# Kernel tuning notes

Hardware: AMD Instinct MI355X
Metric: run time of the kernel (lower is better)

The kernel has to match this reference:

```python
import numpy as np
import jax
import jax.numpy as jnp
from jax import lax


D_MODEL = 1024
BATCH = 8
SEQ = 2048
DEPTH = 2

HEAD_DIM = 64
A_HEADS = D_MODEL // (4 * HEAD_DIM)
IDX_HEADS = 4
IDX_DIM = 64
DSA_TOPK = 256
B_HEADS = D_MODEL // (2 * HEAD_DIM)
B_WIDTH = B_HEADS * HEAD_DIM
DECAY_LORA = 64
AAA_LORA = 64
GATE_LORA = 128
GN_EPS = 64e-5
C_HEADS = D_MODEL // (4 * HEAD_DIM)
CMP_LEN = 32
CMP_STRIDE = 16
CMP_HID = 256
SEL_LEN = 64
SEL_TOPN = 16
WIN = 512
Q_BLOCK = 128
ROPE_THETA = 10000.0
NORM_EPS = 1e-6
NEG = -1e30
MIX_WIDTH = A_HEADS * HEAD_DIM + B_WIDTH + C_HEADS * HEAD_DIM
A_COLS = (A_HEADS * HEAD_DIM, HEAD_DIM, HEAD_DIM, IDX_HEADS * IDX_DIM, IDX_DIM, IDX_HEADS)
B_COLS = (B_WIDTH, B_WIDTH, B_WIDTH, DECAY_LORA, AAA_LORA, GATE_LORA)
C_COLS = (C_HEADS * HEAD_DIM, 6 * HEAD_DIM, 3 * C_HEADS)
IN_COLS = sum(A_COLS) + sum(B_COLS) + sum(C_COLS)
FFN_HIDDEN = ((8 * D_MODEL // 3 + 255) // 256) * 256


def rms_norm(x, g, eps=NORM_EPS):
    xf = x.astype(jnp.float32)
    y = xf * lax.rsqrt(jnp.mean(xf * xf, axis=-1, keepdims=True) + eps)
    return (y * g.astype(jnp.float32)).astype(x.dtype)


def rope(x, pos):
    half = x.shape[-1] // 2
    inv = ROPE_THETA ** (-jnp.arange(half, dtype=jnp.float32) / half)
    ang = pos.astype(jnp.float32)[..., None] * inv
    cos, sin = jnp.cos(ang), jnp.sin(ang)
    xf = x.astype(jnp.float32)
    x1, x2 = xf[..., :half], xf[..., half:]
    return jnp.concatenate([x1 * cos - x2 * sin, x2 * cos + x1 * sin], axis=-1).astype(x.dtype)


def split_cols(z, sizes):
    return jnp.split(z, np.cumsum(sizes)[:-1].tolist(), axis=-1)


def attend(q, k, v, valid):
    s = jnp.einsum('bqhd,bqkd->bqhk', q, k, preferred_element_type=jnp.float32) * HEAD_DIM ** -0.5
    s = jnp.where(valid[:, :, None, :], s, -jnp.inf)
    p = jax.nn.softmax(s, axis=-1).astype(v.dtype)
    return jnp.einsum('bqhk,bqkd->bqhd', p, v)


def dsa_mixer(q, k, v, iq, ik, iw, q_g, k_g):
    B, T = q.shape[:2]
    pos = jnp.arange(T)
    q = rope(rms_norm(q, q_g), pos[:, None])
    k = rope(rms_norm(k, k_g), pos)
    iq = rope(iq, pos[:, None]).astype(jnp.float32)
    ik = rope(ik, pos).astype(jnp.float32)
    iw = iw.astype(jnp.float32)
    topk = min(DSA_TOPK, T // 4)

    def block(i):
        t0 = i * Q_BLOCK
        tq = t0 + jnp.arange(Q_BLOCK)
        qb = lax.dynamic_slice_in_dim(q, t0, Q_BLOCK, axis=1)
        iqb = lax.dynamic_slice_in_dim(iq, t0, Q_BLOCK, axis=1)
        iwb = lax.dynamic_slice_in_dim(iw, t0, Q_BLOCK, axis=1)
        score = jnp.einsum('bqh,bqhs->bqs', iwb,
                           jax.nn.relu(jnp.einsum('bqhd,bsd->bqhs', iqb, ik)))
        score = jnp.where(pos[None, None, :] <= tq[None, :, None], score, -jnp.inf)
        _, idx = lax.top_k(score, topk)
        ks = jax.vmap(lambda kb, ib: kb[ib])(k, idx)
        vs = jax.vmap(lambda vb, ib: vb[ib])(v, idx)
        return attend(qb, ks, vs, idx <= tq[None, :, None])

    o = lax.map(block, jnp.arange(T // Q_BLOCK))
    return jnp.moveaxis(o, 0, 1).reshape(B, T, A_HEADS * HEAD_DIM)


def rwkv7_mixer(zb, mu, w0, w2, a0, a2, g2, k_k, k_a, r_k, ln_w, ln_b):
    B, T, _ = zb.shape
    f32 = jnp.float32
    z_prev = jnp.pad(zb, ((0, 0), (1, 0), (0, 0)))[:, :-1]
    z = zb + (z_prev - zb) * mu
    r, k, v, wd, ad, gd = split_cols(z, B_COLS)
    w_log = -jax.nn.softplus(-(w0 + jnp.tanh(wd) @ w2).astype(f32)) - 0.5
    decay = jnp.exp(-jnp.exp(w_log))
    a = jax.nn.sigmoid((a0 + ad @ a2).astype(f32))
    g = jax.nn.sigmoid(gd) @ g2
    hs = lambda t: t.reshape(B, T, B_HEADS, HEAD_DIM)
    kk = hs((k * k_k).astype(f32))
    kk = kk / jnp.maximum(jnp.linalg.norm(kk, axis=-1, keepdims=True), 1e-12)
    k = hs(k.astype(f32) * (1.0 + (a - 1.0) * k_a))
    r, v, a, decay = hs(r.astype(f32)), hs(v.astype(f32)), hs(a), hs(decay)

    def step(S, inp):
        r_t, w_t, k_t, v_t, kk_t, a_t = inp
        sa = jnp.einsum('bhij,bhj->bhi', S, kk_t)
        S = (S * w_t[:, :, None, :] - sa[..., None] * (kk_t * a_t)[:, :, None, :]
             + v_t[..., None] * k_t[:, :, None, :])
        return S, jnp.einsum('bhij,bhj->bhi', S, r_t)

    xs = tuple(jnp.moveaxis(t, 1, 0) for t in (r, decay, k, v, kk, a))
    S0 = jnp.zeros((B, B_HEADS, HEAD_DIM, HEAD_DIM), f32)
    _, y = lax.scan(step, S0, xs)
    y = jnp.moveaxis(y, 0, 1)
    mean = jnp.mean(y, axis=-1, keepdims=True)
    var = jnp.mean((y - mean) ** 2, axis=-1, keepdims=True)
    y = ((y - mean) * lax.rsqrt(var + GN_EPS)).reshape(B, T, B_WIDTH) * ln_w + ln_b
    bonus = jnp.sum(r * k * r_k, axis=-1, keepdims=True) * v
    y = (y + bonus.reshape(B, T, B_WIDTH)) * g
    return y.astype(zb.dtype)


def nsa_mixer(q, kc, vc, ks, vs, kw, vw, gates, q_g, k_g, pe, w1, w2):
    B, T = q.shape[:2]
    f32 = jnp.float32
    pos = jnp.arange(T)
    scale = HEAD_DIM ** -0.5
    q = rope(rms_norm(q, q_g), pos[:, None])
    n_cmp = (T - CMP_LEN) // CMP_STRIDE + 1
    starts = np.arange(n_cmp) * CMP_STRIDE
    end_pos = starts + CMP_LEN - 1
    blk_idx = starts[:, None] + np.arange(CMP_LEN)[None, :]

    def compress(x, j):
        blk = x[:, blk_idx] + pe[j]
        h = jax.nn.gelu(blk.reshape(B, n_cmp, CMP_LEN * HEAD_DIM) @ w1[j])
        return h @ w2[j]

    k_cmp = rope(rms_norm(compress(kc, 0), k_g), jnp.asarray(end_pos))
    v_cmp = compress(vc, 1)
    s = jnp.einsum('bthd,bnd->bhtn', q, k_cmp, preferred_element_type=f32) * scale
    cmp_valid = jnp.asarray(end_pos)[None, :] <= pos[:, None]
    p = jax.nn.softmax(jnp.where(cmp_valid, s, NEG), axis=-1) * cmp_valid
    o_cmp = jnp.einsum('bhtn,bnd->bthd', p.astype(vc.dtype), v_cmp)
    n_blk = T // SEL_LEN
    sel_start = np.arange(n_blk) * SEL_LEN
    overlap = ((starts[:, None] <= sel_start[None, :] + SEL_LEN - 1)
               & (end_pos[:, None] >= sel_start[None, :])).astype(np.float32)
    imp = jnp.einsum('bhtn,nj->btj', p, jnp.asarray(overlap))
    blk = jnp.arange(n_blk)
    cur = pos // SEL_LEN
    admissible = blk[None, :] * SEL_LEN <= pos[:, None]
    forced = (blk[None, :] == 0) | (blk[None, :] == cur[:, None]) | (blk[None, :] == cur[:, None] - 1)
    imp = jnp.where(admissible, jnp.where(forced, jnp.inf, imp), -jnp.inf)
    top_n = min(SEL_TOPN, n_blk)
    _, sel = lax.top_k(imp, top_n)
    ks = rope(rms_norm(ks, k_g), pos)
    kw = rope(rms_norm(kw, k_g), pos)
    ks_blk = ks.reshape(B, n_blk, SEL_LEN, HEAD_DIM)
    vs_blk = vs.reshape(B, n_blk, SEL_LEN, HEAD_DIM)
    kw_pad = jnp.pad(kw, ((0, 0), (WIN, 0), (0, 0)))
    vw_pad = jnp.pad(vw, ((0, 0), (WIN, 0), (0, 0)))
    in_blk = jnp.arange(SEL_LEN)

    def block(i):
        t0 = i * Q_BLOCK
        tq = t0 + jnp.arange(Q_BLOCK)
        qb = lax.dynamic_slice_in_dim(q, t0, Q_BLOCK, axis=1)
        selb = lax.dynamic_slice_in_dim(sel, t0, Q_BLOCK, axis=1)
        kg = jax.vmap(lambda kb, ib: kb[ib])(ks_blk, selb).reshape(B, Q_BLOCK, top_n * SEL_LEN, HEAD_DIM)
        vg = jax.vmap(lambda vb, ib: vb[ib])(vs_blk, selb).reshape(B, Q_BLOCK, top_n * SEL_LEN, HEAD_DIM)
        kpos = (selb[..., None] * SEL_LEN + in_blk).reshape(B, Q_BLOCK, top_n * SEL_LEN)
        o_slc = attend(qb, kg, vg, kpos <= tq[None, :, None])
        kwb = lax.dynamic_slice_in_dim(kw_pad, t0, WIN + Q_BLOCK, axis=1)
        vwb = lax.dynamic_slice_in_dim(vw_pad, t0, WIN + Q_BLOCK, axis=1)
        wpos = t0 - WIN + jnp.arange(WIN + Q_BLOCK)
        wvalid = ((wpos[None, :] <= tq[:, None]) & (wpos[None, :] > tq[:, None] - WIN)
                  & (wpos[None, :] >= 0))
        sw = jnp.einsum('bqhd,bkd->bqhk', qb, kwb, preferred_element_type=f32) * scale
        sw = jnp.where(wvalid[None, :, None, :], sw, -jnp.inf)
        o_win = jnp.einsum('bqhk,bkd->bqhd', jax.nn.softmax(sw, axis=-1).astype(vwb.dtype), vwb)
        return o_slc, o_win

    o_slc, o_win = lax.map(block, jnp.arange(T // Q_BLOCK))
    unblock = lambda o: jnp.moveaxis(o, 0, 1).reshape(B, T, C_HEADS, HEAD_DIM)
    g = jax.nn.sigmoid(gates.astype(f32)).reshape(B, T, C_HEADS, 3)
    o = g[..., 0:1] * o_cmp + g[..., 1:2] * unblock(o_slc) + g[..., 2:3] * unblock(o_win)
    return o.reshape(B, T, C_HEADS * HEAD_DIM).astype(q.dtype)


def setup_inputs(seed: int = 0) -> dict:
    key = jax.random.key(seed)
    ks = iter(jax.random.split(key, 32))
    nrm = lambda shape, s: jax.random.normal(next(ks), shape, jnp.float32) * s
    L, D = DEPTH, D_MODEL
    return {
        'x': nrm((BATCH, SEQ, D), 1.0),
        'c': nrm((BATCH, D), 1.0),
        'ada_w': nrm((L, D, 6 * D), 0.5 * D ** -0.5),
        'ada_b': nrm((L, 6 * D), 0.01),
        'norm1_g': 1.0 + nrm((L, D), 0.02),
        'w_in': nrm((L, D, IN_COLS), D ** -0.5),
        'dsa_q_g': 1.0 + nrm((L, HEAD_DIM), 0.02),
        'dsa_k_g': 1.0 + nrm((L, HEAD_DIM), 0.02),
        'rwkv_mu': jax.random.uniform(next(ks), (L, sum(B_COLS)), jnp.float32),
        'rwkv_w0': nrm((L, B_WIDTH), 0.5),
        'rwkv_w2': nrm((L, DECAY_LORA, B_WIDTH), DECAY_LORA ** -0.5),
        'rwkv_a0': nrm((L, B_WIDTH), 0.1),
        'rwkv_a2': nrm((L, AAA_LORA, B_WIDTH), AAA_LORA ** -0.5),
        'rwkv_g2': nrm((L, GATE_LORA, B_WIDTH), GATE_LORA ** -0.5),
        'rwkv_k_k': 0.85 + nrm((L, B_WIDTH), 0.05),
        'rwkv_k_a': 1.0 + nrm((L, B_WIDTH), 0.05),
        'rwkv_r_k': nrm((L, B_HEADS, HEAD_DIM), 0.1),
        'rwkv_ln_w': 1.0 + nrm((L, B_WIDTH), 0.02),
        'rwkv_ln_b': nrm((L, B_WIDTH), 0.01),
        'nsa_q_g': 1.0 + nrm((L, HEAD_DIM), 0.02),
        'nsa_k_g': 1.0 + nrm((L, HEAD_DIM), 0.02),
        'nsa_pe': nrm((L, 2, CMP_LEN, HEAD_DIM), 0.02),
        'nsa_w1': nrm((L, 2, CMP_LEN * HEAD_DIM, CMP_HID), (CMP_LEN * HEAD_DIM) ** -0.5),
        'nsa_w2': nrm((L, 2, CMP_HID, HEAD_DIM), CMP_HID ** -0.5),
        'w_out': nrm((L, MIX_WIDTH, D), MIX_WIDTH ** -0.5),
        'norm2_g': 1.0 + nrm((L, D), 0.02),
        'ffn_wi': nrm((L, D, 2 * FFN_HIDDEN), D ** -0.5),
# ... rest of the reference not shown
```

## Files before the change

kernel.hip:

```cpp
#include <hip/hip_runtime.h>
#include <hip/hip_cooperative_groups.h>
#include <cstdio>
#include <cstdint>
namespace cg = cooperative_groups;

typedef _Float16 h16;
typedef _Float16 half8 __attribute__((ext_vector_type(8)));
typedef _Float16 half4 __attribute__((ext_vector_type(4)));
typedef float f32x4 __attribute__((ext_vector_type(4)));
typedef float f32x16 __attribute__((ext_vector_type(16)));
#define LAS __attribute__((address_space(3)))
#define DI __device__ __forceinline__

constexpr int D = 1024, NB = 8, T = 2048, M = NB * T, FF = 2816, DEPTH = 2;
constexpr int ZC = 3328;
constexpr int C_QA = 0, C_KA = 256, C_VA = 320, C_IQ = 384, C_IK = 640, C_IW = 704;
constexpr int C_R = 768, C_K = 1280, C_V = 1792, C_WD = 2304;
constexpr int C_QC = 2560, C_KC = 2816, C_VC = 2880, C_KS = 2944, C_VS = 3008, C_KW = 3072, C_VW = 3136, C_GC = 3200;
constexpr int NTHREADS = 512;
constexpr int LDS_BYTES = 139264;

constexpr size_t MiB = 1u << 20;
constexpr size_t WS_CTL = 0;
constexpr size_t WS_PTRS = 60 * 1024;
constexpr size_t WS_MOD = 64 * 1024;
constexpr size_t WS_CBIAS = 512 * 1024;
constexpr size_t WS_KCMP = 1 * MiB;
constexpr size_t WS_VCMPT = 1 * MiB + 128 * 1024;
constexpr size_t WS_HID = 2 * MiB;
constexpr size_t WS_KA = 4 * MiB, WS_IK = 6 * MiB, WS_KS = 8 * MiB, WS_KW = 10 * MiB;
constexpr size_t WS_VAT = 12 * MiB, WS_VST = 14 * MiB, WS_VWT = 16 * MiB;
constexpr size_t WS_DMASK = 18 * MiB;
constexpr size_t WS_WIN = 22 * MiB;
constexpr size_t WS_WOUT = WS_WIN + 6656 * 1024;
constexpr size_t WS_WI = WS_WOUT + 2 * MiB;
constexpr size_t WS_WO = WS_WI + 11 * MiB;
constexpr size_t WS_W1 = WS_WO + 5632 * 1024;
constexpr size_t WS_WL = WS_W1 + 2 * MiB;
constexpr size_t WS_ACT = 50 * MiB;
constexpr size_t WS_L16 = WS_ACT, WS_KC = WS_ACT + 8 * MiB, WS_VC = WS_ACT + 12 * MiB;
constexpr size_t WS_DEC = 82 * MiB, WS_A = 98 * MiB, WS_G = 114 * MiB;
constexpr size_t WS_Z = 130 * MiB;
constexpr size_t WS_END = 234 * MiB;
static_assert(WS_WL + 768 * 1024 <= WS_ACT, "weights fit");

struct Params { const float* in[28]; float* out; unsigned char* ws; };
enum { I_X = 0, I_C, I_ADAW, I_ADAB, I_N1G, I_WIN, I_DQG, I_DKG, I_MU, I_W0, I_W2, I_A0, I_A2, I_G2, I_KK, I_KA, I_RK, I_LNW, I_LNB,
       I_NQG, I_NKG, I_PE, I_NW1, I_NW2, I_WOUT, I_N2G, I_FWI, I_FWO };

template <int CTRL> DI float dpp_f(float x) { return __builtin_bit_cast(float, __builtin_amdgcn_update_dpp(0, __builtin_bit_cast(int, x), CTRL, 0xF, 0xF, true)); }
DI float quad_sum(float x) { x += dpp_f<0xB1>(x); x += dpp_f<0x4E>(x); return x; }
DI float red8(float x) { x += dpp_f<0xB1>(x); x += dpp_f<0x4E>(x); x += dpp_f<0x141>(x); return x; }
DI float red16(float x) { x += __shfl_xor(x, 1); x += __shfl_xor(x, 2); x += __shfl_xor(x, 4); x += __shfl_xor(x, 8); return x; }
DI float wave_sum(float x) { for (int o = 1; o < 64; o <<= 1) x += __shfl_xor(x, o); return x; }
DI float rcpf_(float x) { return __builtin_amdgcn_rcpf(x); }
DI float rsqf_(float x) { return __builtin_amdgcn_rsqf(x); }
DI float sigmoidf_(float x) { return rcpf_(1.f + __expf(-x)); }
DI int crow(int i, int h) { return (i & 3) + 8 * (i >> 2) + 4 * h; }
#define WSYNC() asm volatile("s_waitcnt lgkmcnt(0)" ::: "memory")
#define MFMA32(a, b, c) __builtin_amdgcn_mfma_f32_32x32x16_f16((a), (b), (c), 0, 0, 0)

template <class Tp> DI Tp* launder_ptr(Tp* p) {
    unsigned lo = (unsigned)(uintptr_t)p, hi = (unsigned)((uintptr_t)p >> 32); asm volatile("" : "+v"(lo), "+v"(hi));
    lo = __builtin_amdgcn_readfirstlane(lo); hi = __builtin_amdgcn_readfirstlane(hi); return (Tp*)(((uintptr_t)hi << 32) | lo); }
DI int lane_id() { return (int)__builtin_amdgcn_mbcnt_hi(~0u, __builtin_amdgcn_mbcnt_lo(~0u, 0u)); }
__shared__ int s_item;
DI int next_item(unsigned* ctr, int tid) {
    __syncthreads();
    if (tid == 0) s_item = (int)atomicAdd(ctr, 1u);
    __syncthreads();
    return s_item;
}

constexpr int BK = 64, HALF = 128, HT = HALF * BK;
DI void stage_rc(int b, int& R, int& C) { int st = b / 1024, sb = b % 1024, swz = sb ^ (((sb >> 9) & 1) << 5); R = (st >> 1) * 16 + swz / 64; C = (st & 1) * 32 + (swz % 64) / 2; }

template <class Epi>
DI void gemm_unit(int tid_in, const h16* __restrict__ A, int lda, const h16* __restrict__ Bt, int ldb, int K, int brow, int bcol, h16* shm, const Epi& epi) {
#define SA(b, h) (shm + ((b) * 2 + (h)) * HT)
#define SB(b, h) (shm + (4 + (b) * 2 + (h)) * HT)
#define STAGE_A(P, br, kt) do { const char* _g = (const char*)(A + ((long)(br) * lda + (long)(kt) * BK)); \
    __builtin_amdgcn_global_load_lds((const unsigned*)(_g + oa0), (LAS unsigned*)((char*)(P) + tidx * 16), 16, 0, 0); \
    __builtin_amdgcn_global_load_lds((const unsigned*)(_g + (size_t)lda * 128 + oa0), (LAS unsigned*)((char*)(P) + tidx * 16 + 8192), 16, 0, 0); } while (0)
#define STAGE_B(P, br, kt) do { const char* _g = (const char*)(Bt + ((long)(br) * ldb + (long)(kt) * BK)); \
    __builtin_amdgcn_global_load_lds((const unsigned*)(_g + ob0), (LAS unsigned*)((char*)(P) + tidx * 16), 16, 0, 0); \
    __builtin_amdgcn_global_load_lds((const unsigned*)(_g + (size_t)ldb * 128 + ob0), (LAS unsigned*)((char*)(P) + tidx * 16 + 8192), 16, 0, 0); } while (0)
#define LDA(dst, b, h) _Pragma("unroll") for (int m = 0; m < 4; ++m) _Pragma("unroll") for (int k = 0; k < 2; ++k) dst[m][k] = *reinterpret_cast<const half8*>((char*)SA(b, h) + la + (m * 2 + k) * 1024)
#define LDB(dst, b, h) _Pragma("unroll") for (int n = 0; n < 2; ++n) _Pragma("unroll") for (int k = 0; k < 2; ++k) dst[n][k] = *reinterpret_cast<const half8*>((char*)SB(b, h) + lb + (n * 2 + k) * 1024)
#define MMA(ai, bj, At_, Bt_) do { __builtin_amdgcn_s_setprio(1); \
    _Pragma("unroll") for (int m = 0; m < 4; ++m) _Pragma("unroll") for (int n = 0; n < 2; ++n) _Pragma("unroll") for (int k = 0; k < 2; ++k) \
        acc[ai][bj][m][n] = __builtin_amdgcn_mfma_f32_16x16x32_f16(Bt_[n][k], At_[m][k], acc[ai][bj][m][n], 0, 0, 0); \
    __builtin_amdgcn_s_setprio(0); } while (0)
#define WAIT_V(n) asm volatile("s_waitcnt vmcnt(" #n ")" ::: "memory")
#define WAIT_L(n) asm volatile("s_waitcnt lgkmcnt(" #n ")" ::: "memory")
#define BAR __builtin_amdgcn_s_barrier()
#define SCHED __builtin_amdgcn_sched_barrier(0)
    int tidx = tid_in; asm volatile("" : "+v"(tidx));
    const int wid = tidx >> 6, lane = tidx & 63, wr = wid >> 2, wc = wid & 3, fr = lane & 15, fq = lane >> 4;
    const int lpart = ((fr * 64 + fq * 16) ^ ((fr >> 3) << 5));
    const int la = wr * 8192 + lpart, lb = wc * 4096 + lpart;
    unsigned oa0, ob0;
    { int _r, _c; stage_rc(tidx * 16, _r, _c); oa0 = (unsigned)(_r * lda + _c) * 2u; ob0 = (unsigned)(_r * ldb + _c) * 2u; }
    f32x4 acc[2][2][4][2] = {};
    half8 At[4][2], B0[2][2], B1[2][2];
    const int nt = K / BK;
    STAGE_B(SB(0, 0), bcol, 0); STAGE_A(SA(0, 0), brow, 0);
    STAGE_B(SB(0, 1), bcol + HALF, 0); STAGE_A(SA(0, 1), brow + HALF, 0);
    if (wr == 1) BAR;
    WAIT_V(4); BAR;
    STAGE_B(SB(1, 0), bcol, 1); STAGE_A(SA(1, 0), brow, 1); STAGE_B(SB(1, 1), bcol + HALF, 1);
    WAIT_V(6); BAR;
    for (int t = 0; t < nt - 2; t += 2) {
        LDB(B0, 0, 0); SCHED; LDA(At, 0, 0); STAGE_A(SA(1, 1), brow + HALF, t + 1);
        WAIT_L(8); BAR; WAIT_L(0); MMA(0, 0, At, B0); BAR; SCHED;
        LDB(B1, 0, 1); STAGE_B(SB(0, 0), bcol, t + 2);
        BAR; WAIT_L(0); MMA(0, 1, At, B1); BAR;
        LDA(At, 0, 1); STAGE_A(SA(0, 0), brow, t + 2);
        BAR; WAIT_L(0); MMA(1, 0, At, B0); BAR; SCHED;
        STAGE_B(SB(0, 1), bcol + HALF, t + 2);
        WAIT_V(6); BAR; MMA(1, 1, At, B1); BAR;
        LDB(B0, 1, 0); SCHED; LDA(At, 1, 0); STAGE_A(SA(0, 1), brow + HALF, t + 2);
        WAIT_L(8); BAR; WAIT_L(0); MMA(0, 0, At, B0); BAR; SCHED;
        LDB(B1, 1, 1); STAGE_B(SB(1, 0), bcol, t + 3);
        BAR; WAIT_L(0); MMA(0, 1, At, B1); BAR;
        LDA(At, 1, 1); STAGE_A(SA(1, 0), brow, t + 3);
        BAR; WAIT_L(0); MMA(1, 0, At, B0); BAR; SCHED;
        STAGE_B(SB(1, 1), bcol + HALF, t + 3);
        WAIT_V(6); BAR; MMA(1, 1, At, B1); BAR;
    }
    { LDB(B0, 0, 0); LDA(At, 0, 0); STAGE_A(SA(1, 1), brow + HALF, nt - 1);
      BAR; WAIT_L(0); MMA(0, 0, At, B0); BAR;
      LDB(B1, 0, 1); BAR; WAIT_L(0); MMA(0, 1, At, B1); BAR;
      LDA(At, 0, 1); WAIT_V(4); BAR; WAIT_L(0); MMA(1, 0, At, B0); MMA(1, 1, At, B1); BAR; }
    { LDB(B0, 1, 0); LDA(At, 1, 0); WAIT_V(2); BAR; WAIT_L(0); MMA(0, 0, At, B0); BAR;
      LDB(B1, 1, 1); WAIT_V(0); BAR; WAIT_L(0); MMA(0, 1, At, B1); BAR;
      LDA(At, 1, 1); BAR; WAIT_L(0); MMA(1, 0, At, B0); MMA(1, 1, At, B1); BAR; }
    if (wr == 0) BAR;
    epi(acc, brow + wr * 64 + fr, bcol + wc * 32 + fq * 4);
    __syncthreads();
}
DI bool unit_order(int L, int nM, int nN, int& pm, int& pn) {
    const int nwg = nM * nN; if (L >= nwg) return false;
    int wgid = L; { const int q = nwg / 8, r = nwg % 8, xcd = wgid % 8, off = wgid / 8; wgid = (xcd < r ? xcd * (q + 1) : r * (q + 1) + (xcd - r) * q) + off; }
    const int nig = 8 * nN, gid = wgid / nig, fm = gid * 8, gsz = (nM - fm) < 8 ? (nM - fm) : 8;
    pm = fm + ((wgid % nig) % gsz); pn = (wgid % nig) / gsz; return true;
}
typedef f32x4 Acc[2][2][4][2];
#define EPI_LOOP _Pragma("unroll") for (int ai = 0; ai < 2; ++ai) _Pragma("unroll") for (int bj = 0; bj < 2; ++bj) _Pragma("unroll") for (int m = 0; m < 4; ++m) _Pragma("unroll") for (int n = 0; n < 2; ++n)
struct EpiZ { h16* z; int ld;
    DI void operator()(Acc& acc, int r0, int c0) const { EPI_LOOP { const int row = r0 + ai * 128 + m * 16, col = c0 + bj * 128 + n * 16;
        half4 v; _Pragma("unroll") for (int j = 0; j < 4; ++j) v[j] = (h16)acc[ai][bj][m][n][j]; *(half4*)(z + (size_t)row * ld + col) = v; } } };
struct EpiLora { h16 *dec, *a, *g; const float *w0, *a0;
    DI void operator()(Acc& acc, int r0, int c0) const { EPI_LOOP { const int row = r0 + ai * 128 + m * 16, col = c0 + bj * 128 + n * 16; half4 v;
        if (col < 512) { _Pragma("unroll") for (int j = 0; j < 4; ++j) { const float lw = w0[col + j] + acc[ai][bj][m][n][j]; v[j] = (h16)__expf(-0.60653066f * sigmoidf_(lw)); } *(half4*)(dec + (size_t)row * 512 + col) = v; }
        else if (col < 1024) { _Pragma("unroll") for (int j = 0; j < 4; ++j) v[j] = (h16)sigmoidf_(a0[col - 512 + j] + acc[ai][bj][m][n][j]); *(half4*)(a + (size_t)row * 512 + col - 512) = v; }
        else { _Pragma("unroll") for (int j = 0; j < 4; ++j) v[j] = (h16)acc[ai][bj][m][n][j]; *(half4*)(g + (size_t)row * 512 + col - 1024) = v; } } } };
struct EpiCmp { h16* hid; const float* bias;
    DI void operator()(Acc& acc, int r0, int c0) const { EPI_LOOP { const int row = r0 + ai * 128 + m * 16, col = c0 + bj * 128 + n * 16; half4 v;
        _Pragma("unroll") for (int j = 0; j < 4; ++j) { const float x = acc[ai][bj][m][n][j] + bias[col + j]; const float u = 0.7978845608f * (x + 0.044715f * x * x * x);
            const float th = 1.f - 2.f * rcpf_(1.f + __expf(2.f * u)); v[j] = (h16)(0.5f * x * (1.f + th)); }
        *(half4*)(hid + (size_t)row * 256 + col) = v; } } };
struct EpiRes { const float* xin; float* xout; const float* gate;
    DI void operator()(Acc& acc, int r0, int c0) const { EPI_LOOP { const int row = r0 + ai * 128 + m * 16, col = c0 + bj * 128 + n * 16;
        const f32x4 xi = *(const f32x4*)(xin + (size_t)row * D + col); const f32x4 gg = *(const f32x4*)(gate + (size_t)(row >> 11) * 6144 + col);
        f32x4 o; _Pragma("unroll") for (int j = 0; j < 4; ++j) o[j] = xi[j] + gg[j] * acc[ai][bj][m][n][j]; *(f32x4*)(xout + (size_t)row * D + col) = o; } } };
struct EpiSwiglu { h16* hid;
    DI void operator()(Acc& acc, int r0, int c0) const { _Pragma("unroll") for (int ai = 0; ai < 2; ++ai) _Pragma("unroll") for (int m = 0; m < 4; ++m) _Pragma("unroll") for (int n = 0; n < 2; ++n) {
        const int row = r0 + ai * 128 + m * 16; const int tcol = c0 & 255, pn = c0 >> 8; const int col = pn * 128 + tcol + n * 16; half4 v;
        _Pragma("unroll") for (int j = 0; j < 4; ++j) { const float gt = acc[ai][0][m][n][j], up = acc[ai][1][m][n][j]; v[j] = (h16)(gt * sigmoidf_(gt) * up); }
        *(half4*)(hid + (size_t)row * FF + col) = v; } } };

struct Ctx {
    float* out; unsigned char* ws; char* lds; unsigned* ctl;
    int tid, lane, wave, gw, ngw;
    template <class Tp> DI Tp* W(size_t off) const { return (Tp*)(ws + off); }
    DI const float* inp(int i) const { const unsigned* t = (const unsigned*)(ws + WS_PTRS) + 2 * i;
        const unsigned lo = __builtin_amdgcn_readfirstlane(t[0]), hi = __builtin_amdgcn_readfirstlane(t[1]); return (const float*)(((uintptr_t)hi << 32) | lo); }
    DI const float* inl(int i, int l, size_t per_layer) const { return inp(i) + (size_t)l * per_layer; }
};

template <class CM>
DI void tr_item(const float* __restrict__ Wsrc, int K, int Nsrc, h16* WT, int k0, int n0, float* scr, int lane, CM cm) {
    const int sc = cm(n0 + (lane & 31));
#pragma unroll 8
    for (int i = 0; i < 32; ++i) { const int kk = 2 * i + (lane >> 5); scr[kk * 33 + (lane & 31)] = sc >= 0 ? Wsrc[(size_t)(k0 + kk) * Nsrc + sc] : 0.f; }
    WSYNC();
    const int c = lane & 7;
#pragma unroll
    for (int j = 0; j < 4; ++j) { const int n = (lane >> 3) + 8 * j; const float* s = scr + (8 * c) * 33 + n; half8 o;
        _Pragma("unroll") for (int q = 0; q < 8; ++q) o[q] = (h16)s[q * 33];
        *(half8*)(WT + (size_t)(n0 + n) * K + k0 + 8 * c) = o; }
    WSYNC();
}
DI void convert_weights(const Ctx& c, int l) {
    float* scr = (float*)(c.lds + c.wave * 8448);
    constexpr int I_IN = 16 * 104, I_OUT = 16 * 32, I_FI = 16 * 176, I_FO = 44 * 32, I_W1 = 32 * 8;
    constexpr int NIT = I_IN + I_OUT + I_FI + I_FO + 2 * I_W1;
    for (int it = c.gw; it < NIT; it += c.ngw) {
        int r = it;
        if (r < I_IN) { tr_item(c.inl(I_WIN, l, (size_t)D * 3152), D, 3152, c.W<h16>(WS_WIN), (r / 104) * 64, (r % 104) * 32, scr, c.lane,
                                [](int n) { return n < 708 ? n : (n < 768 ? -1 : (n < 3212 ? n - 60 : -1)); }); continue; } r -= I_IN;
        if (r < I_OUT) { tr_item(c.inl(I_WOUT, l, (size_t)D * D), D, D, c.W<h16>(WS_WOUT), (r / 32) * 64, (r % 32) * 32, scr, c.lane, [](int n) { return n; }); continue; } r -= I_OUT;
        if (r < I_FI) { tr_item(c.inl(I_FWI, l, (size_t)D * 2 * FF), D, 2 * FF, c.W<h16>(WS_WI), (r / 176) * 64, (r % 176) * 32, scr, c.lane,
                                [](int n) { const int pn = n >> 8, q = n & 255; return q < 128 ? pn * 128 + q : FF + pn * 128 + (q - 128); }); continue; } r -= I_FI;
        if (r < I_FO) { tr_item(c.inl(I_FWO, l, (size_t)FF * D), FF, D, c.W<h16>(WS_WO), (r / 32) * 64, (r % 32) * 32, scr, c.lane, [](int n) { return n; }); continue; } r -= I_FO;
        const int j = r / I_W1; r %= I_W1;
        tr_item(c.inl(I_NW1, l, (size_t)2 * 2048 * 256) + (size_t)j * 2048 * 256, 2048, 256, c.W<h16>(WS_W1) + (size_t)j * 256 * 2048, (r / 8) * 64, (r % 8) * 32, scr, c.lane, [](int n) { return n; });
    }
    const float* w2 = c.inl(I_W2, l, 64 * 512); const float* a2 = c.inl(I_A2, l, 64 * 512); const float* g2 = c.inl(I_G2, l, 128 * 512);
    h16* wl = c.W<h16>(WS_WL);
    for (int e = blockIdx.x * NTHREADS + c.tid; e < 1536 * 256; e += gridDim.x * NTHREADS) {
        const int n = e >> 8, k = e & 255; float v = 0.f;
        if (n < 512) { if (k < 64) v = w2[k * 512 + n]; }
        else if (n < 1024) { if (k >= 64 && k < 128) v = a2[(k - 64) * 512 + n - 512]; }
        else { if (k >= 128) v = g2[(k - 128) * 512 + n - 1024]; }
        wl[e] = (h16)v;
    }
}
template <int NV>
DI void gemv_item(const Ctx& c, const float* aL, int K, const float* __restrict__ Wsrc, int N, int n0, const float* bias, float* out, int out_stride, float* red) {
    const int nl = c.tid & 31, kc = c.tid >> 5, kper = K / 16;
    float acc[NV]; for (int v = 0; v < NV; ++v) acc[v] = 0.f;
    for (int k = kc * kper; k < (kc + 1) * kper; ++k) { const float w = Wsrc[(size_t)k * N + n0 + nl]; for (int v = 0; v < NV; ++v) acc[v] += aL[v * K + k] * w; }
    for (int v = 0; v < NV; ++v) red[(kc * NV + v) * 32 + nl] = acc[v];
// ... 144 lines not shown
    Flash f; f.init();
    const int ntile = (t0 + 7) / 32 + 1;
    for (int kt = 0; kt < ntile; ++kt) { const unsigned word = mrow[kt]; if (__ballot(word != 0u) == 0ull) continue;
        flash_tile(f, qf, Kb, Vt, T, 32 * kt, lane, [&](int i) { return ((word >> crow(i, hf)) & 1u) != 0u; }); }
    const float lt = f.l + __shfl_xor(f.l, 32), inv = rcpf_(lt);
    _Pragma("unroll") for (int i = 0; i < 16; ++i) { f.o0[i] *= inv; f.o1[i] *= inv; }
    store_o(c.W<h16>(WS_ACT) + (size_t)m * D + hd * 64, f.o0, f.o1, hf);
}
DI void nsa_attn_wave(const Ctx& c, int b, int t0) {
    const int lane = c.lane, w = c.wave, r = lane & 31, hf = lane >> 5, hd = r & 3, qi = r >> 2, t = t0 + qi, m = b * T + t;
    const h16* zrow = c.W<h16>(WS_Z) + (size_t)m * ZC;
    half8 qf[4]; _Pragma("unroll") for (int ks = 0; ks < 4; ++ks) qf[ks] = *(const half8*)(zrow + C_QC + hd * 64 + 8 * hf + 16 * ks);
    const float g0 = sigmoidf_((float)zrow[C_GC + hd * 3 + 0]), g1 = sigmoidf_((float)zrow[C_GC + hd * 3 + 1]), g2 = sigmoidf_((float)zrow[C_GC + hd * 3 + 2]);
    float* GS = (float*)(c.lds + w * 4096); float* LA = GS + 256; float* IMPF = GS + 512; unsigned* SELM = (unsigned*)(GS + 768);
    f32x16 a0, a1;
    {
        const h16* Kc = c.W<h16>(WS_KCMP) + (size_t)b * 128 * 64; const h16* Vc = c.W<h16>(WS_VCMPT) + (size_t)b * 64 * 128;
        const int nmax = t >= 31 ? ((t - 31) >> 4) : -1;
        f32x16 s[4]; float mxv = -1e30f;
        _Pragma("unroll") for (int tl = 0; tl < 4; ++tl) { const h16* kr = Kc + (size_t)(32 * tl + r) * 64 + 8 * hf; f32x16 a = {};
            _Pragma("unroll") for (int ks = 0; ks < 4; ++ks) { const half8 kf = *(const half8*)(kr + 16 * ks); a = MFMA32(kf, qf[ks], a); }
            _Pragma("unroll") for (int i = 0; i < 16; ++i) { const int n = 32 * tl + crow(i, hf); a[i] = n <= nmax ? a[i] : -1e30f; mxv = fmaxf(mxv, a[i]); }
            s[tl] = a; }
        mxv = fmaxf(mxv, __shfl_xor(mxv, 32));
        float sum = 0.f;
        _Pragma("unroll") for (int tl = 0; tl < 4; ++tl) _Pragma("unroll") for (int i = 0; i < 16; ++i) { const float p = s[tl][i] > -1e29f ? __expf(s[tl][i] - mxv) : 0.f; s[tl][i] = p; sum += p; }
        sum += __shfl_xor(sum, 32);
        const float inv = sum > 0.f ? rcpf_(sum) : 0.f;
        f32x16 o0 = {}, o1 = {};
        _Pragma("unroll") for (int tl = 0; tl < 4; ++tl) { _Pragma("unroll") for (int i = 0; i < 16; ++i) s[tl][i] *= inv;
            _Pragma("unroll") for (int st = 0; st < 2; ++st) { half8 pf; _Pragma("unroll") for (int j = 0; j < 8; ++j) pf[j] = (h16)s[tl][8 * st + j];
                const h16* vp0 = Vc + (size_t)r * 128 + 32 * tl + 16 * st + 4 * hf; const h16* vp1 = vp0 + 32 * 128;
                const half4 x0 = *(const half4*)vp0, y0 = *(const half4*)(vp0 + 8), x1 = *(const half4*)vp1, y1 = *(const half4*)(vp1 + 8);
                o0 = MFMA32(__builtin_shufflevector(x0, y0, 0, 1, 2, 3, 4, 5, 6, 7), pf, o0); o1 = MFMA32(__builtin_shufflevector(x1, y1, 0, 1, 2, 3, 4, 5, 6, 7), pf, o1); } }
        _Pragma("unroll") for (int i = 0; i < 16; ++i) { a0[i] = g0 * o0[i]; a1[i] = g0 * o1[i]; }
        _Pragma("unroll") for (int tl = 0; tl < 4; ++tl) _Pragma("unroll") for (int g = 0; g < 4; ++g) { const int G = 8 * tl + 2 * g + hf;
            const float gs = quad_sum((s[tl][4 * g] + s[tl][4 * g + 1]) + (s[tl][4 * g + 2] + s[tl][4 * g + 3])); const float la = quad_sum(s[tl][4 * g + 3]);
            if (hd == 0) { GS[qi * 32 + G] = gs; LA[qi * 32 + G] = la; } }
        WSYNC();
        _Pragma("unroll") for (int it = 0; it < 4; ++it) { const int q = (lane >> 5) + 2 * it, j = lane & 31, tq = t0 + q, cur = tq >> 6;
            const float imp = GS[q * 32 + j] + (j > 0 ? LA[q * 32 + j - 1] : 0.f);
            const bool adm = (j * 64 <= tq), forced = (j == 0) || (j == cur) || (j == cur - 1);
            IMPF[q * 32 + j] = adm ? (forced ? __builtin_inff() : imp) : -__builtin_inff(); }
        WSYNC();
        _Pragma("unroll") for (int it = 0; it < 4; ++it) { const int q = (lane >> 5) + 2 * it, j = lane & 31; const float mv = IMPF[q * 32 + j]; int rank = 0;
            _Pragma("unroll") for (int jj = 0; jj < 32; ++jj) { const float ov = IMPF[q * 32 + jj]; rank += (ov > mv || (ov == mv && jj < j)) ? 1 : 0; }
            const unsigned long long bs = __ballot(rank < 16);
            if (lane == 0) { SELM[2 * it] = (unsigned)bs; SELM[2 * it + 1] = (unsigned)(bs >> 32); } }
        WSYNC();
    }
    const unsigned selmask = SELM[qi];
    WSYNC();
    {
        const h16* Kb = c.W<h16>(WS_KS) + (size_t)b * T * 64; const h16* Vt = c.W<h16>(WS_VST) + (size_t)b * 64 * T;
        Flash f; f.init();
        const int ntile = (t0 + 7) / 32 + 1;
        for (int kt = 0; kt < ntile; ++kt) { const bool bit = ((selmask >> (kt >> 1)) & 1u) != 0u; if (__ballot(bit) == 0ull) continue;
            const int key0 = 32 * kt; flash_tile(f, qf, Kb, Vt, T, key0, lane, [&](int i) { return bit && (key0 + crow(i, hf) <= t); }); }
        const float lt = f.l + __shfl_xor(f.l, 32), sc = g1 * rcpf_(lt);
        _Pragma("unroll") for (int i = 0; i < 16; ++i) { a0[i] += sc * f.o0[i]; a1[i] += sc * f.o1[i]; }
    }
    {
        const h16* Kb = c.W<h16>(WS_KW) + (size_t)b * T * 64; const h16* Vt = c.W<h16>(WS_VWT) + (size_t)b * 64 * T;
        Flash f; f.init();
        const int lo = (t0 - 511 > 0 ? t0 - 511 : 0) >> 5, hiT = (t0 + 7) >> 5;
        for (int kt = lo; kt <= hiT; ++kt) { const int key0 = 32 * kt;
            flash_tile(f, qf, Kb, Vt, T, key0, lane, [&](int i) { const int key = key0 + crow(i, hf); return key <= t && key > t - 512; }); }
        const float lt = f.l + __shfl_xor(f.l, 32), sc = g2 * rcpf_(lt);
        _Pragma("unroll") for (int i = 0; i < 16; ++i) { a0[i] += sc * f.o0[i]; a1[i] += sc * f.o1[i]; }
    }
    store_o(c.W<h16>(WS_ACT) + (size_t)m * D + 768 + hd * 64, a0, a1, hf);
}

DI void rwkv_item(const Ctx& c, int l, int item) {
    const int b = item >> 3, h = item & 7; const int tid = c.tid, lane = c.lane, w = c.wave;
    float* kkL = (float*)c.lds; float* wL = kkL + 2048; float* kpL = wL + 2048; float* bbL = kpL + 2048; float* rrL = bbL + 2048; float* vvL = rrL + 2048; float* yL = vvL + 2048;
    const h16* Z = c.W<h16>(WS_Z); const h16* DEC = c.W<h16>(WS_DEC); const h16* AA = c.W<h16>(WS_A); const h16* GG = c.W<h16>(WS_G); h16* MIX = c.W<h16>(WS_ACT);
    const float* mu = c.inl(I_MU, l, 1792); const float* k_k = c.inl(I_KK, l, 512); const float* k_a = c.inl(I_KA, l, 512); const float* r_k = c.inl(I_RK, l, 512);
    const float* ln_w = c.inl(I_LNW, l, 512); const float* ln_b = c.inl(I_LNB, l, 512);
    const int s_ = tid >> 4, ch = (tid & 15) * 4, col = h * 64 + ch;
    float mur[4], muk[4], muv[4], kkc[4], kac[4], rkc[4], lw[4], lb[4];
    _Pragma("unroll") for (int q = 0; q < 4; ++q) { mur[q] = mu[col + q]; muk[q] = mu[512 + col + q]; muv[q] = mu[1024 + col + q]; kkc[q] = k_k[col + q]; kac[q] = k_a[col + q]; rkc[q] = r_k[col + q]; lw[q] = ln_w[col + q]; lb[q] = ln_b[col + q]; }
    const int rl = lane >> 3, cc = lane & 7, irow = 8 * w + rl, j0 = 8 * cc;
    float S[8]; _Pragma("unroll") for (int q = 0; q < 8; ++q) S[q] = 0.f;
    for (int chunk = 0; chunk < 64; ++chunk) {
        const int tt0 = chunk * 32; const int m = b * T + tt0 + s_;
        __syncthreads();
        {
            const h16* zr = Z + (size_t)m * ZC; const bool hasp = (tt0 + s_) > 0;
            const half4 r4 = *(const half4*)(zr + C_R + col), k4 = *(const half4*)(zr + C_K + col), v4 = *(const half4*)(zr + C_V + col);
            half4 rp = {0, 0, 0, 0}, kp_ = {0, 0, 0, 0}, vp = {0, 0, 0, 0};
            if (hasp) { rp = *(const half4*)(zr - ZC + C_R + col); kp_ = *(const half4*)(zr - ZC + C_K + col); vp = *(const half4*)(zr - ZC + C_V + col); }
            const half4 d4 = *(const half4*)(DEC + (size_t)m * 512 + col), a4 = *(const half4*)(AA + (size_t)m * 512 + col);
            float rr[4], kx[4], vv[4], kr[4]; float ss = 0.f;
            _Pragma("unroll") for (int q = 0; q < 4; ++q) { const float r0 = (float)r4[q], k0 = (float)k4[q], v0 = (float)v4[q];
                rr[q] = r0 + ((float)rp[q] - r0) * mur[q]; kx[q] = k0 + ((float)kp_[q] - k0) * muk[q]; vv[q] = v0 + ((float)vp[q] - v0) * muv[q];
                kr[q] = kx[q] * kkc[q]; ss += kr[q] * kr[q]; }
            ss = red16(ss); const float inrm = rcpf_(fmaxf(__builtin_amdgcn_sqrtf(ss), 1e-12f));
            f32x4 o_kk, o_w, o_kp, o_bb, o_r, o_v;
            _Pragma("unroll") for (int q = 0; q < 4; ++q) { const float a = (float)a4[q]; const float kk = kr[q] * inrm;
                o_kk[q] = kk; o_w[q] = (float)d4[q]; o_kp[q] = kx[q] * (1.f + (a - 1.f) * kac[q]); o_bb[q] = kk * a; o_r[q] = rr[q]; o_v[q] = vv[q]; }
            *(f32x4*)(kkL + s_ * 64 + ch) = o_kk; *(f32x4*)(wL + s_ * 64 + ch) = o_w; *(f32x4*)(kpL + s_ * 64 + ch) = o_kp;
            *(f32x4*)(bbL + s_ * 64 + ch) = o_bb; *(f32x4*)(rrL + s_ * 64 + ch) = o_r; *(f32x4*)(vvL + s_ * 64 + ch) = o_v;
        }
        __syncthreads();
#pragma unroll 4
        for (int s = 0; s < 32; ++s) {
            const f32x4 ka = *(const f32x4*)(kkL + s * 64 + j0), kb = *(const f32x4*)(kkL + s * 64 + j0 + 4);
            const f32x4 wa = *(const f32x4*)(wL + s * 64 + j0), wb = *(const f32x4*)(wL + s * 64 + j0 + 4);
            const f32x4 pa = *(const f32x4*)(kpL + s * 64 + j0), pb = *(const f32x4*)(kpL + s * 64 + j0 + 4);
            const f32x4 ba = *(const f32x4*)(bbL + s * 64 + j0), bb = *(const f32x4*)(bbL + s * 64 + j0 + 4);
            const f32x4 ra = *(const f32x4*)(rrL + s * 64 + j0), rb = *(const f32x4*)(rrL + s * 64 + j0 + 4);
            const float vv = vvL[s * 64 + irow];
            float sa = 0.f, sb = 0.f;
            _Pragma("unroll") for (int q = 0; q < 4; ++q) { sa += S[q] * ka[q]; sb += S[4 + q] * kb[q]; }
            sa = red8(sa + sb);
            float ya = 0.f, yb = 0.f;
            _Pragma("unroll") for (int q = 0; q < 4; ++q) { S[q] = S[q] * wa[q] + (vv * pa[q] - sa * ba[q]); S[4 + q] = S[4 + q] * wb[q] + (vv * pb[q] - sa * bb[q]); ya += S[q] * ra[q]; yb += S[4 + q] * rb[q]; }
            const float y = red8(ya + yb);
            if (cc == 0) yL[s * 64 + irow] = y;
        }
        __syncthreads();
        {
            const f32x4 y4 = *(const f32x4*)(yL + s_ * 64 + ch); const f32x4 r4 = *(const f32x4*)(rrL + s_ * 64 + ch), p4 = *(const f32x4*)(kpL + s_ * 64 + ch), v4 = *(const f32x4*)(vvL + s_ * 64 + ch);
            const float mean = red16((y4[0] + y4[1]) + (y4[2] + y4[3])) * (1.f / 64.f);
            float vs = 0.f, bs = 0.f; _Pragma("unroll") for (int q = 0; q < 4; ++q) { const float d = y4[q] - mean; vs += d * d; bs += r4[q] * p4[q] * rkc[q]; }
            const float rstd = rsqf_(red16(vs) * (1.f / 64.f) + 64e-5f); bs = red16(bs);
            const half4 g4 = *(const half4*)(GG + (size_t)m * 512 + col); half4 o;
            _Pragma("unroll") for (int q = 0; q < 4; ++q) o[q] = (h16)((((y4[q] - mean) * rstd * lw[q] + lb[q]) + bs * v4[q]) * (float)g4[q]);
            *(half4*)(MIX + (size_t)m * D + 256 + col) = o;
        }
    }
}

DI void phase_cmp2(const Ctx& c, int l) {
    const h16* HID = c.W<h16>(WS_HID); const float* w2 = c.inl(I_NW2, l, 2 * 256 * 64); const float* nkg = c.inl(I_NKG, l, 64);
    const int lane = c.lane; const bool hi = lane >= 32; const float inv = powf(10000.f, -(float)(lane & 31) * (1.f / 32.f));
    for (int it = c.gw; it < 2 * 1024; it += c.ngw) { const int j = it >> 10, rrow = it & 1023, b = rrow >> 7, n = rrow & 127;
        float acc = 0.f;
        if (n < 127) { const h16* hr = HID + ((size_t)j * 1024 + rrow) * 256; const float* wj = w2 + (size_t)j * 256 * 64;
            for (int k = 0; k < 256; k += 8) { const half8 hv = *(const half8*)(hr + k); _Pragma("unroll") for (int q = 0; q < 8; ++q) acc += (float)hv[q] * wj[(k + q) * 64 + lane]; } }
        if (j == 0) { const float ss = wave_sum(acc * acc); float y = acc * rsqf_(ss * (1.f / 64.f) + 1e-6f) * nkg[lane];
            const float ang = (float)(16 * n + 31) * inv; const float cs = cosf(ang), sn = sinf(ang); const float o = __shfl_xor(y, 32); y = hi ? y * cs + o * sn : y * cs - o * sn;
            c.W<h16>(WS_KCMP)[((size_t)b * 128 + n) * 64 + lane] = (h16)(n < 127 ? y : 0.f); }
        else c.W<h16>(WS_VCMPT)[((size_t)b * 64 + lane) * 128 + n] = (h16)acc; }
}

__global__ void __launch_bounds__(NTHREADS) fwd_kernel(Params p) {
    extern __shared__ __attribute__((aligned(16))) char lds[];
    cg::grid_group grid = cg::this_grid();
    Ctx c; c.out = p.out; c.ws = p.ws; c.lds = lds; c.ctl = (unsigned*)(p.ws + WS_CTL);
    c.wave = __builtin_amdgcn_readfirstlane(threadIdx.x >> 6); c.lane = lane_id(); c.tid = c.wave * 64 + c.lane; c.gw = blockIdx.x * 8 + c.wave; c.ngw = gridDim.x * 8;
    if (c.tid < 28) ((const float**)(p.ws + WS_PTRS))[c.tid] = p.in[c.tid];
    __threadfence(); __syncthreads();
    h16* ACT = c.W<h16>(WS_ACT); h16* Z = c.W<h16>(WS_Z);

#define PH() do { c.ws = launder_ptr(c.ws); c.out = launder_ptr(c.out); c.lane = lane_id(); asm volatile("" : "+v"(c.lane)); c.tid = c.wave * 64 + c.lane; c.gw = blockIdx.x * 8 + c.wave; } while (0)
    phase_mod(c);
#pragma unroll 1
    for (int l = 0; l < DEPTH; ++l) {
        const float* mod_l = c.W<float>(WS_MOD) + (size_t)l * 8 * 6144;
        PH(); convert_weights(c, l);
        PH(); phase_cbias(c, l);
        if (l == 0) grid.sync();
        PH();
        phase_norm(c, l == 0 ? c.inp(I_X) : c.out, c.inl(I_N1G, l, D), mod_l, 0, 1024);
        grid.sync(); PH();
        phase_gemm(c, ACT, D, c.W<h16>(WS_WIN), D, D, 64, 13, EpiZ{Z, ZC});
        grid.sync(); PH();
        phase_prep(c, l);
        grid.sync(); PH();
        {
            unsigned* ctr = c.ctl + 16 * (2 * l);
            for (;;) { const int it = next_item(ctr, c.tid); if (it >= 8 + 384 + 1024) break; PH();
                if (it < 8) { const int j = it >> 2, pm = it & 3;
                    gemm_unit(c.tid, c.W<h16>(j ? WS_VC : WS_KC), 1024, c.W<h16>(WS_W1) + (size_t)j * 256 * 2048, 2048, 2048, pm * 256, 0, (h16*)lds, EpiCmp{c.W<h16>(WS_HID) + (size_t)j * 1024 * 256, c.W<float>(WS_CBIAS) + j * 256}); }
                else if (it < 392) { const int u = it - 8, pm = u / 6, pn = u % 6;
                    gemm_unit(c.tid, c.W<h16>(WS_L16), 256, c.W<h16>(WS_WL), 256, 256, pm * 256, pn * 256, (h16*)lds, EpiLora{c.W<h16>(WS_DEC), c.W<h16>(WS_A), c.W<h16>(WS_G), c.inl(I_W0, l, 512), c.inl(I_A0, l, 512)}); }
                else dsa_select_item(c, 1023 - (it - 392)); }
        }
        grid.sync(); PH();
        phase_cmp2(c, l);
        grid.sync(); PH();
        {
            unsigned* ctr = c.ctl + 16 * (2 * l + 1);
            for (;;) { const int it = next_item(ctr, c.tid); if (it >= 64 + 512) break; PH();
                if (it < 64) rwkv_item(c, l, it);
                else { const int a = it - 64; const int kind = a >> 8, idx = 255 - (a & 255); const int b = idx & 7, qb = idx >> 3; const int t0 = qb * 64 + c.wave * 8;
                    if (kind == 0) nsa_attn_wave(c, b, t0); else dsa_attn_wave(c, b, t0); } }
        }
        grid.sync(); PH();
        phase_gemm(c, ACT, D, c.W<h16>(WS_WOUT), D, D, 64, 4, EpiRes{l == 0 ? c.inp(I_X) : c.out, c.out, mod_l + 2048});
        grid.sync(); PH();
        phase_norm(c, c.out, c.inl(I_N2G, l, D), mod_l, 3072, 4096);
        grid.sync(); PH();
        phase_gemm(c, ACT, D, c.W<h16>(WS_WI), D, D, 64, 22, EpiSwiglu{Z});
        grid.sync(); PH();
        phase_gemm(c, Z, FF, c.W<h16>(WS_WO), FF, FF, 64, 4, EpiRes{c.out, c.out, mod_l + 5120});
        grid.sync(); PH();
    }
}

extern "C" void kernel_launch(void* const* d_in, const int* in_sizes, int n_in, void* d_out, int out_size, void* d_ws, size_t ws_size, hipStream_t stream) {
    static int grid_blocks = 0;
    if (grid_blocks == 0) {
        if (n_in != 28 || ws_size < WS_END) { fprintf(stderr, "kernel_launch: unexpected n_in %d / ws %zu\n", n_in, ws_size); grid_blocks = -1; return; }
        int dev = 0, cus = 0, per_cu = 0;
        hipGetDevice(&dev); hipDeviceGetAttribute(&cus, hipDeviceAttributeMultiprocessorCount, dev);
        hipFuncSetAttribute((const void*)fwd_kernel, hipFuncAttributeMaxDynamicSharedMemorySize, LDS_BYTES);
        hipOccupancyMaxActiveBlocksPerMultiprocessor(&per_cu, (const void*)fwd_kernel, NTHREADS, LDS_BYTES);
        if (per_cu < 1) { fprintf(stderr, "kernel_launch: occupancy query says %d blocks/CU\n", per_cu); per_cu = 1; }
        grid_blocks = cus * 1;
    }
    if (grid_blocks < 0) return;
    hipMemsetAsync((char*)d_ws + WS_CTL, 0, 64 * 1024, stream);
    Params p{};
    for (int i = 0; i < 28; ++i) p.in[i] = (const float*)d_in[i];
    p.out = (float*)d_out; p.ws = (unsigned char*)d_ws;
    void* args[] = {&p};
    hipError_t e = hipLaunchCooperativeKernel((const void*)fwd_kernel, dim3(grid_blocks), dim3(NTHREADS), args, LDS_BYTES, stream);
    if (e != hipSuccess) fprintf(stderr, "cooperative launch failed: %s (grid %d)\n", hipGetErrorString(e), grid_blocks);
}
```

Baseline: 3.727 ms.

## Replace cooperative grid.sync with hierarchical per-XCD atomic barrier

Introduces a two-level grid barrier: blocks first arrive on a per-XCD counter, then one representative per XCD arrives on a top-level counter, and generation counters release waiters. Every phase boundary grid.sync in the layer loop is swapped for this barrier. The aim is to cut cross-die atomic contention and the latency of the cooperative-groups barrier on a multi-XCD chip. It adds spin loops with a timeout escape and depends on a first-barrier census of blocks per XCD, so a timeout or a miscount would silently break correctness.

```diff
diff --git a/kernel.hip b/kernel.hip
--- a/kernel.hip
+++ b/kernel.hip
@@ -70,6 +70,58 @@
     if (tid == 0) s_item = (int)atomicAdd(ctr, 1u);
     __syncthreads();
     return s_item;
+}
+
+
+#define XB_TMO      128
+#define XB_XCNT(j)  (256  + 64 * (j))
+#define XB_XSUB(j)  (1280 + 64 * (j))
+#define XB_XGEN(j)  (2304 + 64 * (j))
+#define XB_TOP      3328
+#define XB_TOPGEN   3392
+#define XB_SPIN_CAP (1u << 22)
+DI unsigned xb_ld(unsigned* p) { return __hip_atomic_load(p, __ATOMIC_RELAXED, __HIP_MEMORY_SCOPE_AGENT); }
+DI unsigned xb_add(unsigned* p, unsigned v) { return __hip_atomic_fetch_add(p, v, __ATOMIC_RELAXED, __HIP_MEMORY_SCOPE_AGENT); }
+DI unsigned xb_xcc_id() { return (unsigned)__builtin_amdgcn_s_getreg((3 << 11) | 20) & 0xFu; }
+#define XB_SPIN(cond, bar) do { unsigned _sp = 0; while (cond) { __builtin_amdgcn_s_sleep(1); \
+    if ((++_sp & 255u) == 0u) { if (xb_ld(&(bar)[XB_TMO])) break; if (_sp > XB_SPIN_CAP) { atomicAdd(&(bar)[XB_TMO], 1u); break; } } } } while (0)
+__shared__ unsigned s_xb[2];
+DI void xcd_barrier_complete(unsigned* bar, unsigned x, unsigned& nloc, unsigned& nx) {
+    const unsigned G = gridDim.x; unsigned sum, cnt, mine, sp = 0u;
+    for (;;) { sum = 0u; cnt = 0u; mine = 0u;
+        _Pragma("unroll") for (unsigned j = 0; j < 16; ++j) { const unsigned c = xb_ld(&bar[XB_XCNT(j)]); sum += c; cnt += (c > 0u) ? 1u : 0u; mine = (j == x) ? c : mine; }
+        if (sum == G) break;
+        __builtin_amdgcn_s_sleep(1);
+        if ((++sp & 255u) == 0u) { if (xb_ld(&bar[XB_TMO])) break; if (sp > XB_SPIN_CAP) { atomicAdd(&bar[XB_TMO], 1u); break; } } }
+    nloc = mine > 0u ? mine : 1u; nx = cnt > 0u ? cnt : 1u;
+}
+DI void xcd_barrier(unsigned* bar, int tid) {
+    asm volatile("s_waitcnt vmcnt(0)" ::: "memory");
+    __syncthreads();
+    if (tid == 0) {
+        __builtin_amdgcn_s_waitcnt(0);
+        const unsigned x = xb_xcc_id();
+        unsigned nloc = s_xb[0], nx = s_xb[1];
+        if (nloc == 0u) { xcd_barrier_complete(bar, x, nloc, nx); s_xb[0] = nloc; s_xb[1] = nx; }
+        const unsigned old = xb_add(&bar[XB_XSUB(x)], 1u);
+        const unsigned gen = old / nloc;
+        if (old + 1u == (gen + 1u) * nloc) {
+            __builtin_amdgcn_fence(__ATOMIC_RELEASE, "agent");
+            asm volatile("s_waitcnt vmcnt(0)" ::: "memory");
+            const unsigned og = xb_add(&bar[XB_TOP], 1u);
+            const unsigned tg = og / nx;
+            if (og + 1u == (tg + 1u) * nx) xb_add(&bar[XB_TOPGEN], 1u);
+            else XB_SPIN(xb_ld(&bar[XB_TOPGEN]) == tg, bar);
+            __builtin_amdgcn_fence(__ATOMIC_ACQUIRE, "agent");
+            xb_add(&bar[XB_XGEN(x)], 1u);
+            asm volatile("s_waitcnt vmcnt(0)" ::: "memory");
+        } else {
+            XB_SPIN(xb_ld(&bar[XB_XGEN(x)]) == gen, bar);
+            __builtin_amdgcn_fence(__ATOMIC_ACQUIRE, "agent");
+            asm volatile("s_waitcnt vmcnt(0)" ::: "memory");
+        }
+    }
+    __syncthreads();
 }
 
 constexpr int BK = 64, HALF = 128, HT = HALF * BK;
@@ -520,7 +572,10 @@
     Ctx c; c.out = p.out; c.ws = p.ws; c.lds = lds; c.ctl = (unsigned*)(p.ws + WS_CTL);
     c.wave = __builtin_amdgcn_readfirstlane(threadIdx.x >> 6); c.lane = lane_id(); c.tid = c.wave * 64 + c.lane; c.gw = blockIdx.x * 8 + c.wave; c.ngw = gridDim.x * 8;
     if (c.tid < 28) ((const float**)(p.ws + WS_PTRS))[c.tid] = p.in[c.tid];
+    unsigned* xbar = c.ctl + 4096;
+    if (c.tid == 0) { s_xb[0] = 0u; s_xb[1] = 0u; (void)xb_add(&xbar[XB_XCNT(xb_xcc_id())], 1u); }
     __threadfence(); __syncthreads();
+#define GSYNC() do { xcd_barrier(c.ctl + 4096, c.tid); PH(); } while (0)
     h16* ACT = c.W<h16>(WS_ACT); h16* Z = c.W<h16>(WS_Z);
 
 #define PH() do { c.ws = launder_ptr(c.ws); c.out = launder_ptr(c.out); c.lane = lane_id(); asm volatile("" : "+v"(c.lane)); c.tid = c.wave * 64 + c.lane; c.gw = blockIdx.x * 8 + c.wave; } while (0)
@@ -533,11 +588,11 @@
         if (l == 0) grid.sync();
         PH();
         phase_norm(c, l == 0 ? c.inp(I_X) : c.out, c.inl(I_N1G, l, D), mod_l, 0, 1024);
-        grid.sync(); PH();
+        GSYNC();
         phase_gemm(c, ACT, D, c.W<h16>(WS_WIN), D, D, 64, 13, EpiZ{Z, ZC});
-        grid.sync(); PH();
+        GSYNC();
         phase_prep(c, l);
-        grid.sync(); PH();
+        GSYNC();
         {
             unsigned* ctr = c.ctl + 16 * (2 * l);
             for (;;) { const int it = next_item(ctr, c.tid); if (it >= 8 + 384 + 1024) break; PH();
@@ -547,9 +602,9 @@
                     gemm_unit(c.tid, c.W<h16>(WS_L16), 256, c.W<h16>(WS_WL), 256, 256, pm * 256, pn * 256, (h16*)lds, EpiLora{c.W<h16>(WS_DEC), c.W<h16>(WS_A), c.W<h16>(WS_G), c.inl(I_W0, l, 512), c.inl(I_A0, l, 512)}); }
                 else dsa_select_item(c, 1023 - (it - 392)); }
         }
-        grid.sync(); PH();
+        GSYNC();
         phase_cmp2(c, l);
-        grid.sync(); PH();
+        GSYNC();
         {
             unsigned* ctr = c.ctl + 16 * (2 * l + 1);
             for (;;) { const int it = next_item(ctr, c.tid); if (it >= 64 + 512) break; PH();
@@ -557,15 +612,15 @@
                 else { const int a = it - 64; const int kind = a >> 8, idx = 255 - (a & 255); const int b = idx & 7, qb = idx >> 3; const int t0 = qb * 64 + c.wave * 8;
                     if (kind == 0) nsa_attn_wave(c, b, t0); else dsa_attn_wave(c, b, t0); } }
         }
-        grid.sync(); PH();
+        GSYNC();
         phase_gemm(c, ACT, D, c.W<h16>(WS_WOUT), D, D, 64, 4, EpiRes{l == 0 ? c.inp(I_X) : c.out, c.out, mod_l + 2048});
-        grid.sync(); PH();
+        GSYNC();
         phase_norm(c, c.out, c.inl(I_N2G, l, D), mod_l, 3072, 4096);
-        grid.sync(); PH();
+        GSYNC();
         phase_gemm(c, ACT, D, c.W<h16>(WS_WI), D, D, 64, 22, EpiSwiglu{Z});
-        grid.sync(); PH();
+        GSYNC();
         phase_gemm(c, Z, FF, c.W<h16>(WS_WO), FF, FF, 64, 4, EpiRes{c.out, c.out, mod_l + 5120});
-        grid.sync(); PH();
+        GSYNC();
     }
 }
 
```

Measured after the change: 3.303 ms. 1.13x faster.
